# Optimization experiments

Hardware: AMD Instinct MI355X
Metric: run time of the kernel (lower is better)

The kernel has to match this reference:

```python
"""Hybrid autoregressive decoder trunk: DEPTH interleaved layers alternating a GLA
(gated linear attention, chunked) token mixer and an HGRN2 (gated linear recurrence with
state expansion) token mixer. Every layer also runs a 4-head cross-attention into 256
memory tokens as a parallel head group of the same sub-layer. Each layer is followed by a
squared-ReLU MLP. Pre-RMSNorm everywhere, plain residual adds, one final RMSNorm.

Inputs:  x   (BATCH, SEQ, D_MODEL) float32
         mem (BATCH, MEM_LEN, D_MODEL) float32
         per-layer parameters (see setup_inputs)
Output:  (BATCH, SEQ, D_MODEL)
"""
import jax, jax.numpy as jnp
from jax import lax
import numpy as np

D_MODEL = 1024
BATCH = 4
SEQ = 8192
DEPTH = 4

MEM_LEN = 256
N_MIXERS = 2
CHUNK = 64
NORM_EPS = 1e-6
GLA_HEADS = 4
GLA_DK = (D_MODEL // 2) // GLA_HEADS
GLA_DV = D_MODEL // GLA_HEADS
GLA_GATE_RANK = 16
GLA_TAU = 16.0
HGRN_EXPAND = 128
HGRN_HEADS = D_MODEL // HGRN_EXPAND
HGRN_DF = HGRN_EXPAND
HGRN_FDIM = HGRN_HEADS * HGRN_DF
HGRN_DI = D_MODEL // HGRN_HEADS
XA_HEADS = 4
XA_DH = 128
XA_DIM = XA_HEADS * XA_DH
MLP_HIDDEN = 4 * D_MODEL
MIX_OUT_DIM = D_MODEL + XA_DIM
GLA_SPLITS = (GLA_HEADS * GLA_DK, GLA_HEADS * GLA_DK, GLA_HEADS * GLA_DV, GLA_GATE_RANK, D_MODEL, XA_DIM)
HGRN_SPLITS = (HGRN_FDIM, HGRN_FDIM, D_MODEL, D_MODEL, XA_DIM)
GLA_IN_DIM = sum(GLA_SPLITS)
HGRN_IN_DIM = sum(HGRN_SPLITS)


def rms_norm(x, gain):
    x32 = x.astype(jnp.float32)
    y = x32 * lax.rsqrt(jnp.mean(x32 * x32, axis=-1, keepdims=True) + NORM_EPS)
    return (y * gain.astype(jnp.float32)).astype(x.dtype)


def split_cols(a, sizes):
    idx = [int(v) for v in np.cumsum(sizes)[:-1]]
    return jnp.split(a, idx, axis=-1)


def chunked_gated_linear_attention(q, k, v, log_decay):
    """Causal recurrence S_t = diag(exp(log_decay_t)) S_{t-1} + k_t^T v_t, o_t = q_t S_t.
    q, k, log_decay: (B, T, H, dk); v: (B, T, H, dv); returns (B, T, H, dv) float32.
    Chunkwise form: intra-chunk exact masked decays, inter-chunk state carried by lax.scan."""
    B, T, H, dk = q.shape
    dv = v.shape[-1]
    n = T // CHUNK

    def to_chunks(a):
        return a.astype(jnp.float32).reshape(B, n, CHUNK, H, a.shape[-1]).transpose(1, 0, 3, 2, 4)

    causal = jnp.tril(jnp.ones((CHUNK, CHUNK), dtype=bool))[None, None, :, :, None]

    def step(S, inp):
        qb, kb, vb, gb = inp
        b = jnp.cumsum(gb, axis=2)
        rel = jnp.exp(jnp.where(causal, b[:, :, :, None, :] - b[:, :, None, :, :], -jnp.inf))
        attn = jnp.einsum('bhtd,bhsd,bhtsd->bhts', qb, kb, rel)
        o = (jnp.einsum('bhtd,bhdv->bhtv', qb * jnp.exp(b), S)
             + jnp.einsum('bhts,bhsv->bhtv', attn, vb))
        b_last = b[:, :, -1, :]
        S = (jnp.exp(b_last)[..., None] * S
             + jnp.einsum('bhsd,bhsv->bhdv', kb * jnp.exp(b_last[:, :, None, :] - b), vb))
        return S, o

    S0 = jnp.zeros((B, H, dk, dv), jnp.float32)
    _, o = lax.scan(step, S0, (to_chunks(q), to_chunks(k), to_chunks(v), to_chunks(log_decay)))
    return o.transpose(1, 0, 3, 2, 4).reshape(B, T, H, dv)


def gla_branch(h, w_in, w_gate2, b_gate, out_gain):
    """GLA token mixer. Returns (mixer values (B,T,D_MODEL), memory queries (B,T,XA_DIM))."""
    B, T, _ = h.shape
    q, k, v, g_lr, r, xq = split_cols(h @ w_in, GLA_SPLITS)
    q = q.reshape(B, T, GLA_HEADS, GLA_DK) * (GLA_DK ** -0.5)
    k = k.reshape(B, T, GLA_HEADS, GLA_DK)
    v = v.reshape(B, T, GLA_HEADS, GLA_DV)
    z = (g_lr @ w_gate2 + b_gate).astype(jnp.float32)
    log_alpha = (jax.nn.log_sigmoid(z) / GLA_TAU).reshape(B, T, GLA_HEADS, GLA_DK)
    o = chunked_gated_linear_attention(q, k, v, log_alpha)
    o = rms_norm(o, out_gain) * jax.nn.silu(r.astype(jnp.float32)).reshape(B, T, GLA_HEADS, GLA_DV)
    return o.reshape(B, T, D_MODEL).astype(h.dtype), xq


def hgrn2_branch(h, w_in, lower_bound, out_gain):
    """HGRN2 token mixer with forget-gate lower bound. Returns (values, memory queries)."""
    B, T, _ = h.shape
    q, f, i, g, xq = split_cols(h @ w_in, HGRN_SPLITS)
    q = jax.nn.silu(q).reshape(B, T, HGRN_HEADS, HGRN_DF) * (HGRN_DF ** -0.5)
    lb = lower_bound.astype(jnp.float32)
    forget = lb + (1.0 - lb) * jax.nn.sigmoid(f.astype(jnp.float32))
    k = (1.0 - forget).reshape(B, T, HGRN_HEADS, HGRN_DF)
    log_f = jnp.log(forget).reshape(B, T, HGRN_HEADS, HGRN_DF)
    i = i.reshape(B, T, HGRN_HEADS, HGRN_DI)
    o = chunked_gated_linear_attention(q, k, i, log_f)
    o = rms_norm(o, out_gain) * jax.nn.silu(g.astype(jnp.float32)).reshape(B, T, HGRN_HEADS, HGRN_DI)
    return o.reshape(B, T, D_MODEL).astype(h.dtype), xq


def memory_cross_attention(xq, m, w_kv):
    """4-head softmax cross-attention from every position into the memory tokens.
    xq: (B,T,XA_DIM); m: normed memory (B,MEM_LEN,D_MODEL). Returns (B,T,XA_DIM)."""
    B, T, _ = xq.shape
    km, vm = split_cols(m @ w_kv, (XA_DIM, XA_DIM))
    qh = xq.reshape(B, T, XA_HEADS, XA_DH)
    km = km.reshape(B, -1, XA_HEADS, XA_DH)
    vm = vm.reshape(B, -1, XA_HEADS, XA_DH)
    scores = jnp.einsum('bthd,bmhd->bhtm', qh, km).astype(jnp.float32) * (XA_DH ** -0.5)
    p = jax.nn.softmax(scores, axis=-1).astype(vm.dtype)
    out = jnp.einsum('bhtm,bmhd->bthd', p, vm)
    return out.reshape(B, T, XA_DIM)


def sq_relu_mlp(h, w_up, w_down):
    u = jax.nn.relu(h @ w_up)
    return (u * u) @ w_down


def setup_inputs(seed: int = 0) -> dict:
    key = jax.random.key(seed)
    ks = jax.random.split(key, 20)
    n_gla = len(range(0, DEPTH, N_MIXERS))
    n_hgrn = len(range(1, DEPTH, N_MIXERS))
    f32 = jnp.float32

    def w(k, shape, fan_in):
        return jax.random.normal(k, shape, f32) * (fan_in ** -0.5)

    def gain(k, shape):
        return 1.0 + 0.02 * jax.random.normal(k, shape, f32)

    return {
        "x": jax.random.normal(ks[0], (BATCH, SEQ, D_MODEL), f32),
        "mem": jax.random.normal(ks[1], (BATCH, MEM_LEN, D_MODEL), f32),
        "norm_mix": gain(ks[2], (DEPTH, D_MODEL)),
        "norm_mem": gain(ks[3], (DEPTH, D_MODEL)),
        "w_kv": w(ks[4], (DEPTH, D_MODEL, 2 * XA_DIM), D_MODEL),
        "w_out": w(ks[5], (DEPTH, MIX_OUT_DIM, D_MODEL), MIX_OUT_DIM),
        "norm_mlp": gain(ks[6], (DEPTH, D_MODEL)),
        "w_up": w(ks[7], (DEPTH, D_MODEL, MLP_HIDDEN), D_MODEL),
        "w_down": w(ks[8], (DEPTH, MLP_HIDDEN, D_MODEL), MLP_HIDDEN),
        "gla_w_in": w(ks[9], (n_gla, D_MODEL, GLA_IN_DIM), D_MODEL),
        "gla_w_gate2": w(ks[10], (n_gla, GLA_GATE_RANK, GLA_HEADS * GLA_DK), GLA_GATE_RANK),
        "gla_b_gate": 0.1 * jax.random.normal(ks[11], (n_gla, GLA_HEADS * GLA_DK), f32),
        "gla_out_gain": gain(ks[12], (n_gla, GLA_DV)),
        "hgrn_w_in": w(ks[13], (n_hgrn, D_MODEL, HGRN_IN_DIM), D_MODEL),
        "hgrn_lower_bounds": 0.1 * jax.random.normal(ks[14], (DEPTH, HGRN_FDIM), f32),
        "hgrn_out_gain": gain(ks[15], (n_hgrn, HGRN_DI)),
        "final_norm": gain(ks[16], (D_MODEL,)),
    }


def reference(x, mem, norm_mix, norm_mem, w_kv, w_out, norm_mlp, w_up, w_down,
              gla_w_in, gla_w_gate2, gla_b_gate, gla_out_gain,
              hgrn_w_in, hgrn_lower_bounds, hgrn_out_gain, final_norm):
    p = jax.nn.softmax(hgrn_lower_bounds.astype(jnp.float32), axis=0)
    lower_bounds = jnp.cumsum(p, axis=0) - p[0]

    for i in range(DEPTH):
        j = i // N_MIXERS
        h = rms_norm(x, norm_mix[i])
        m = rms_norm(mem, norm_mem[i])
        if i % N_MIXERS == 0:
            y_mix, xq = gla_branch(h, gla_w_in[j], gla_w_gate2[j], gla_b_gate[j], gla_out_gain[j])
        else:
            y_mix, xq = hgrn2_branch(h, hgrn_w_in[j], lower_bounds[i], hgrn_out_gain[j])
        y_mem = memory_cross_attention(xq, m, w_kv[i])
        x = x + jnp.concatenate([y_mix, y_mem.astype(y_mix.dtype)], axis=-1) @ w_out[i]
        x = x + sq_relu_mlp(rms_norm(x, norm_mlp[i]), w_up[i], w_down[i])
    return rms_norm(x, final_norm)
```

## Files before the change

### kernel.hip

```cpp
#include <hip/hip_runtime.h>
#include <hip/hip_cooperative_groups.h>
#include <cstdio>
#include <cstdint>
namespace cg = cooperative_groups;

#ifndef EXP
#define EXP 0
#endif
#ifndef ONE_LAUNCH
#define ONE_LAUNCH 1
#endif

namespace pg8 {
#define PG8_LAS __attribute__((address_space(3)))
typedef unsigned short bf16_t;
typedef short bf16x8 __attribute__((ext_vector_type(8)));
typedef float f32x4 __attribute__((ext_vector_type(4)));
typedef unsigned u32x4 __attribute__((ext_vector_type(4)));
typedef unsigned u32x2 __attribute__((ext_vector_type(2)));
constexpr int BM = 256, BK = 64, HALF = 128, HTB = HALF * BK * 2, STAGE_BYTES = 8 * HTB, NXCD = 8, WGM = 8;

__host__ __device__ __forceinline__ int lds_byte(int r, int c) { const int st = (r >> 4) * 2 + (c >> 5), rr = r & 15, cc = c & 31, ob = rr * 64 + cc * 2; return st * 1024 + (ob ^ (((ob >> 9) & 1) << 5)); }
__host__ __device__ __forceinline__ void stage_rc(int b, int& R, int& C) { const int st = b / 1024, sb = b % 1024, swz = sb ^ (((sb >> 9) & 1) << 5); R = (st >> 1) * 16 + swz / 64; C = (st & 1) * 32 + (swz % 64) / 2; }
__host__ __device__ __forceinline__ int perm32(int rho) { const int n = rho >> 4, i = rho & 15; return 8 * (i >> 2) + 4 * n + (i & 3); }
// ... 32 lines not shown
    if (MODE == 1) return fsilu(v);
    if (MODE == 2) { const float z = v + a; const float ls = fminf(z, 0.f) - __logf(1.0f + __expf(-fabsf(z))); return ls * 0.0625f; }
    if (MODE == 3) { const float sg = fsigmoid(v); return __logf(a + (1.0f - a) * sg); }
    if (MODE == 4) return fsilu(v) * 0.08838834764831845f;
    if (MODE == 5) { const float r = fmaxf(v, 0.f); return r * r; }
    return v;
}
struct EpiAll {
    static constexpr bool AFTER_DRAIN = false;
    int kind, ldc, hgrn, M;
    bf16_t* O;
    const float* ss;
    const float* aux;
    const float* xin;
    float* xout;
    template <int MODE> __device__ __forceinline__ void body_proj(const f32x4 (&acc)[2][2][4][2], const Unit& u, int wr, int wc, int fr, int fq) const {
        const int row0 = u.pm * BM + wr * 64 + fr, col0 = u.pn * BM + wc * 32 + 8 * fq;
        f32x4 av[2][2];
#pragma unroll
        for (int bj = 0; bj < 2; ++bj)
#pragma unroll
            for (int n = 0; n < 2; ++n) av[bj][n] = (MODE == 2 || MODE == 3) ? *(const f32x4*)(aux + (col0 - 1024) + bj * HALF + 4 * n) : (f32x4){0.f, 0.f, 0.f, 0.f};
#pragma unroll
        for (int ai = 0; ai < 2; ++ai)
#pragma unroll
            for (int m = 0; m < 4; ++m) { const int row = row0 + ai * HALF + m * 16; const float rstd = row_rstd(ss, M, row, fq, fq * 16 + fr); bf16_t* rowp = O + (size_t)row * ldc + col0;
#pragma unroll
                for (int bj = 0; bj < 2; ++bj) { f32x4 v0 = acc[ai][bj][m][0] * rstd, v1 = acc[ai][bj][m][1] * rstd;
#pragma unroll
                    for (int j = 0; j < 4; ++j) { v0[j] = proj_act<MODE>(v0[j], av[bj][0][j]); v1[j] = proj_act<MODE>(v1[j], av[bj][1][j]); }
                    u32x4 w; w.x = cvt_pk_bf16(v0[0], v0[1]); w.y = cvt_pk_bf16(v0[2], v0[3]); w.z = cvt_pk_bf16(v1[0], v1[1]); w.w = cvt_pk_bf16(v1[2], v1[3]);
                    *(u32x4*)(rowp + bj * HALF) = w; } }
    }
    __device__ __forceinline__ void body_res(const f32x4 (&acc)[2][2][4][2], const Unit& u, int wr, int wc, int fr, int fq) const {
        const int row0 = u.pm * BM + wr * 64 + fr, col0 = u.pn * BM + wc * 32 + 4 * fq; float* ssw = (float*)ss;
#pragma unroll
        for (int ai = 0; ai < 2; ++ai)
#pragma unroll
            for (int m = 0; m < 4; ++m) { const int row = row0 + ai * HALF + m * 16; const size_t off = (size_t)row * 1024 + col0; float s = 0.f;
#pragma unroll
                for (int bj = 0; bj < 2; ++bj)
#pragma unroll
                    for (int n = 0; n < 2; ++n) { const f32x4 o = *(const f32x4*)(xin + off + bj * HALF + n * 16) + acc[ai][bj][m][n];
                        *(f32x4*)(xout + off + bj * HALF + n * 16) = o; s += (o[0] * o[0] + o[1] * o[1]) + (o[2] * o[2] + o[3] * o[3]);
                        u32x2 w; w.x = cvt_pk_bf16(o[0], o[1]); w.y = cvt_pk_bf16(o[2], o[3]); *(u32x2*)(O + off + bj * HALF + n * 16) = w; }
                s += shx(s, 16, fq * 16 + fr); s += shx(s, 32, fq * 16 + fr);
                if (fq == 0) ssw[(size_t)(u.pn * 4 + wc) * M + row] = s; }
    }
    __device__ __forceinline__ void body_kv(const f32x4 (&acc)[2][2][4][2], const Unit& u, int wr, int wc, int fr, int fq) const {
        const int row0 = u.pm * BM + wr * 64 + fr, layer = u.pn >> 2, cl0 = (u.pn & 3) * BM + wc * 32 + 4 * fq; bf16_t* VMT = (bf16_t*)xout;
#pragma unroll
        for (int ai = 0; ai < 2; ++ai)
#pragma unroll
            for (int m = 0; m < 4; ++m) { const int row = row0 + ai * HALF + m * 16; const float rstd = rsqrtf(ss[row] * (1.0f / 1024.0f) + 1e-6f);
#pragma unroll
                for (int bj = 0; bj < 2; ++bj)
#pragma unroll
                    for (int n = 0; n < 2; ++n) { const f32x4 o = acc[ai][bj][m][n] * rstd; const int cl = cl0 + bj * HALF + n * 16;
                        if (cl < 512) { u32x2 w; w.x = cvt_pk_bf16(o[0], o[1]); w.y = cvt_pk_bf16(o[2], o[3]); *(u32x2*)(O + ((size_t)layer * 1024 + row) * 512 + cl) = w; }
                        else { const unsigned lo = cvt_pk_bf16(o[0], o[1]), hi = cvt_pk_bf16(o[2], o[3]); bf16_t* d = VMT + ((size_t)(layer * 4 + (row >> 8)) * 512 + (cl - 512)) * 256 + (row & 255);
                            d[0] = (bf16_t)(lo & 0xffff); d[256] = (bf16_t)(lo >> 16); d[512] = (bf16_t)(hi & 0xffff); d[768] = (bf16_t)(hi >> 16); } } }
    }
    __device__ __forceinline__ void operator()(const f32x4 (&acc)[2][2][4][2], const Unit& u, int wr, int wc, int fr, int fq) const {
        if (kind == 0) {
            int mode;
            if (!hgrn) mode = (u.pn >= 4 && u.pn < 6) ? 2 : ((u.pn >= 6 && u.pn < 10) ? 1 : 0);
            else mode = u.pn < 4 ? 4 : (u.pn < 8 ? 3 : (u.pn < 12 ? 1 : 0));
            if (mode == 0) body_proj<0>(acc, u, wr, wc, fr, fq); else if (mode == 1) body_proj<1>(acc, u, wr, wc, fr, fq); else if (mode == 2) body_proj<2>(acc, u, wr, wc, fr, fq);
            else if (mode == 3) body_proj<3>(acc, u, wr, wc, fr, fq); else body_proj<4>(acc, u, wr, wc, fr, fq);
        } else if (kind == 1) body_proj<5>(acc, u, wr, wc, fr, fq);
        else if (kind == 2) body_res(acc, u, wr, wc, fr, fq);
        else body_kv(acc, u, wr, wc, fr, fq);
    }
};

template <class Epi, class Sched, bool ALIGN_EPI = false, bool SP2 = false>
__device__ __forceinline__ void gemm_phase(PG8_LAS unsigned char* lds, const Gemm g, const Sched& S, const Epi& E, const int tid) {
    const int wid = __builtin_amdgcn_readfirstlane(tid >> 6), lane = tid & 63, wr = wid >> 2, wc = wid & 3, fr = lane & 15, fq = lane >> 4;
    const int K = g.K, nt = K / BK;
    unsigned voffA[2], voffB[2];
#pragma unroll
    for (int i = 0; i < 2; ++i) { int R, C; stage_rc(tid * 16 + i * 8192, R, C); const int Rb = g.perm ? ((R & ~31) + perm32(R & 31)) : R;
        voffA[i] = (unsigned)(R * g.lda + C) * 2u; voffB[i] = (unsigned)(Rb * K + C) * 2u; }
    const size_t kstep = (size_t)(BK * 2);
    const size_t hstepA = (size_t)HALF * g.lda * 2, hstepB = (size_t)HALF * K * 2;
    const size_t tstepA = 2 * hstepA, tstepB = 2 * hstepB;
    const unsigned ldsw = (unsigned)wid * 1024u;
    const int aoff = lds_byte(wr * 64 + fr, fq * 8), boff = lds_byte(wc * 32 + fr, fq * 8);
#define PG8_SA(b, h) (((b) * 2 + (h)) * HTB)
#define PG8_SB(b, h) ((4 + (b) * 2 + (h)) * HTB)
#define PG8_STAGE(bufoff, gbase, voff) do { _Pragma("unroll") for (int _i = 0; _i < 2; ++_i) \
        __builtin_amdgcn_global_load_lds((const unsigned*)((const char*)(gbase) + (voff)[_i]), (PG8_LAS unsigned*)(lds + (bufoff) + ldsw + _i * 8192), 16, 0, 0); } while (0)
#define PG8_LDA(dst, b, h) do { _Pragma("unroll") for (int m = 0; m < 4; ++m) _Pragma("unroll") for (int k = 0; k < 2; ++k) dst[m][k] = *(const PG8_LAS bf16x8*)(lds + PG8_SA(b, h) + aoff + m * 2048 + k * 1024); } while (0)
#define PG8_LDB(dst, b, h) do { _Pragma("unroll") for (int n = 0; n < 2; ++n) _Pragma("unroll") for (int k = 0; k < 2; ++k) dst[n][k] = *(const PG8_LAS bf16x8*)(lds + PG8_SB(b, h) + boff + n * 2048 + k * 1024); } while (0)
#define PG8_MMA(ai, bj, At, Bt) do { __builtin_amdgcn_s_setprio(1); _Pragma("unroll") for (int m = 0; m < 4; ++m) _Pragma("unroll") for (int n = 0; n < 2; ++n) _Pragma("unroll") for (int k = 0; k < 2; ++k) \
        acc[ai][bj][m][n] = __builtin_amdgcn_mfma_f32_16x16x32_bf16(Bt[n][k], At[m][k], acc[ai][bj][m][n], 0, 0, 0); __builtin_amdgcn_s_setprio(0); } while (0)
#define PG8_WAIT_V(n) asm volatile("s_waitcnt vmcnt(" #n ")" ::: "memory")
#define PG8_WAIT_L(n) asm volatile("s_waitcnt lgkmcnt(" #n ")" ::: "memory")
#define PG8_BAR __builtin_amdgcn_s_barrier()
#define PG8_SCHED __builtin_amdgcn_sched_barrier(0)
    Unit cur, nxt; int ui = 0;
    if (!S.next(0, cur)) return;
    f32x4 acc[2][2][4][2];
#pragma unroll
// ... 237 lines not shown
            SEG(wd, D, FF, 0, 1024, Wdn, 0, (const float*)nullptr, 0, 0, 1.f)
            { const int kb = r >> 3, cb = r & 7, k = kb * 64 + lane; const float* g2 = Pp->gla_w_gate2 + (size_t)j * 16 * 512 + cb * 64;
              const f32x4* wr4 = (const f32x4*)(wi + (size_t)k * 3600 + 2048); const f32x4 w0 = wr4[0], w1 = wr4[1], w2 = wr4[2], w3 = wr4[3]; const float gk = gmix[k];
              for (int c = 0; c < 64; ++c) { float s = 0.f;
#pragma unroll
                  for (int q = 0; q < 4; ++q) { s += w0[q] * g2[q * 512 + c]; s += w1[q] * g2[(4 + q) * 512 + c]; s += w2[q] * g2[(8 + q) * 512 + c]; s += w3[q] * g2[(12 + q) * 512 + c]; }
                  Win[(size_t)(1024 + cb * 64 + c) * D + k] = (bf16)f2bf(s * gk); } }
        }
    } else {
        const float* wi = Pp->hgrn_w_in + (size_t)j * D * 4608; const float* og = Pp->hgrn_out_gain + (size_t)j * 128;
        const int total = 16 * (32 + 32 + 32 + 32 + 16) + 24 * 32 + 16 * 128 + 64 * 32;
        for (int it = gw; it < total; it += ngw) { int r = it;
            SEG(wi, 4608, D, 0, 1024, Win, 0, gmix, 1023, D, 1.f)
            SEG(wi, 4608, D, 1024, 1024, Win, 1024, gmix, 1023, D, 1.f)
            SEG(wi, 4608, D, 2048, 1024, Win, 3072, gmix, 1023, D, 1.f)
            SEG(wi, 4608, D, 3072, 1024, Win, 2048, gmix, 1023, D, 1.f)
            SEG(wi, 4608, D, 4096, 512, Win, 4096, gmix, 1023, D, QS)
            SEG(wo, D, KOUT, 0, 1024, Wout, 0, og, 127, 1024, 1.f)
            SEG(wu, FF, D, 0, 4096, Wup, 0, gmlp, 1023, D, 1.f)
            { const int nblk_ = 32; transpose_item(wd, D, FF, 0, Wdn, 0, (const float*)nullptr, 0, 0, 1.f, scr, r, nblk_, lane); }
        }
    }
}
template <class PT> __device__ __forceinline__ void prologue(PT Pp, LAS unsigned char* lds, int gw, int ngw, int wave, int lane) {
    convert_layer(Pp, 0, lds, gw, ngw, wave, lane);
    { LAS float* scr = (LAS float*)(lds + wave * 16384); bf16* Wkv = (bf16*)(Pp->ws + WS_WKV);
      const int per = 16 * 32, total = 4 * per;
      for (int it = gw; it < total; it += ngw) { const int L = it / per, r = it % per;
          transpose_item(Pp->w_kv + (size_t)L * D * 1024, 1024, D, 0, Wkv + (size_t)L * 1024 * D, 0, Pp->norm_mem + (size_t)L * D, 1023, D, 1.f, scr, r, 32, lane); } }
    { float* LB = (float*)(Pp->ws + WS_LB);
      for (int c = gw * 64 + lane; c < 1024; c += ngw * 64) { const float v0 = Pp->hgrn_lb[c], v1 = Pp->hgrn_lb[1024 + c], v2 = Pp->hgrn_lb[2048 + c], v3 = Pp->hgrn_lb[3072 + c];
          const float mx = fmaxf(fmaxf(v0, v1), fmaxf(v2, v3)); const float e0 = expf(v0 - mx), e1 = expf(v1 - mx), e2 = expf(v2 - mx), e3 = expf(v3 - mx); const float inv = 1.0f / (e0 + e1 + e2 + e3);
          LB[c] = 0.f; LB[1024 + c] = e1 * inv; LB[2048 + c] = (e1 + e2) * inv; LB[3072 + c] = (e1 + e2 + e3) * inv; } }
    bf16* XB = (bf16*)(Pp->ws + WS_XB); float* SS = (float*)(Pp->ws + WS_SS); bf16* MB = (bf16*)(Pp->ws + WS_MEMB); float* SSM = (float*)(Pp->ws + WS_SSM);
    for (int m = gw; m < M + MROWS; m += ngw) {
        const bool ism = m >= M; const int row = ism ? m - M : m;
        const f32x4* xr = (const f32x4*)((ism ? Pp->mem : Pp->x) + (size_t)row * D) + lane; unsigned long long* o8 = (unsigned long long*)((ism ? MB : XB) + (size_t)row * D) + lane;
        float s = 0.f;
#pragma unroll
        for (int j = 0; j < 4; ++j) { const f32x4 v = xr[64 * j]; s += (v.x * v.x + v.y * v.y) + (v.z * v.z + v.w * v.w); o8[64 * j] = (unsigned long long)pk2(v.x, v.y) | ((unsigned long long)pk2(v.z, v.w) << 32); }
        s = wave_sum(s, lane);
        if (ism) { if (lane == 0) SSM[row] = s; }
        else if (lane < 16) SS[(size_t)lane * M + row] = lane == 0 ? s : 0.f;
    }
}
constexpr int KT_STR = 144;
constexpr int QS_STR = 272;
constexpr int VS_STR = 528;
constexpr int L_TOT = 0;
constexpr int L_LA = 2048;
constexpr int L_QS = L_LA + 64 * QS_STR;
constexpr int L_KS = L_QS + 64 * QS_STR;
constexpr int L_VS = L_KS + 64 * QS_STR;
constexpr int L_VT = L_VS + 64 * VS_STR;
constexpr int L_KT = L_VT + 256 * KT_STR;
constexpr int L_AT = L_KT;
constexpr int L_RED = L_KT + 128 * KT_STR;
static_assert(L_RED + 2048 <= LDS_BYTES - 64, "mixer LDS map");

template <int DV>
__device__ __forceinline__ void load_raw_v(const bf16* base, int ld, int vcol, int tid, u32x4 (&rv)[DV / 64]) {
#pragma unroll
    for (int i = 0; i < DV / 64; ++i) { const int c = tid + i * NT, row = c / (DV / 8), part = c % (DV / 8); rv[i] = *(const u32x4*)(base + (size_t)row * ld + vcol + part * 8); }
}
template <int DV>
__device__ __forceinline__ void store_raw_v(LAS unsigned char* lds, int tid, const u32x4 (&rv)[DV / 64]) {
#pragma unroll
// ... 59 lines not shown
        { unsigned w[8];
#pragma unroll
          for (int i = 0; i < 8; ++i) w[i] = pk2(kv[2 * i] * __expf(-bb[2 * i]), kv[2 * i + 1] * __expf(-bb[2 * i + 1]));
          LAS u32x4* dst = (LAS u32x4*)(lds + L_KT + d * KT_STR + rg * 32);
          dst[0] = (u32x4){w[0], w[1], w[2], w[3]}; dst[1] = (u32x4){w[4], w[5], w[6], w[7]}; }
        if (rg == 0) DEC[(size_t)u * 128 + d] = __expf(blast);
        __syncthreads();
        f32x4 acc[8][NTW];
#pragma unroll
        for (int mt = 0; mt < 8; ++mt)
#pragma unroll
            for (int nt = 0; nt < NTW; ++nt) acc[mt][nt] = (f32x4){0.f, 0.f, 0.f, 0.f};
#pragma unroll
        for (int kk = 0; kk < 2; ++kk) {
            bf16x8 bfr[NTW];
#pragma unroll
            for (int nt = 0; nt < NTW; ++nt) bfr[nt] = *(const LAS bf16x8*)(lds + L_VT + ((wave * NTW + nt) * 16 + l15) * KT_STR + (kk * 32 + 8 * g) * 2);
#pragma unroll
            for (int mt = 0; mt < 8; ++mt) { const bf16x8 afr = *(const LAS bf16x8*)(lds + L_KT + (mt * 16 + l15) * KT_STR + (kk * 32 + 8 * g) * 2);
#pragma unroll
                for (int nt = 0; nt < NTW; ++nt) acc[mt][nt] = MFMA16(afr, bfr[nt], acc[mt][nt]); }
        }
#pragma unroll
        for (int mt = 0; mt < 8; ++mt)
#pragma unroll
            for (int nt = 0; nt < NTW; ++nt) asm volatile("s_nop 7\n\ts_nop 7" : "+v"(acc[mt][nt]));
#pragma unroll
        for (int nt = 0; nt < NTW; ++nt) { bf16* gp = GS + ((size_t)u * DV + (wave * NTW + nt) * 16 + l15) * 128 + 4 * g;
#pragma unroll
            for (int mt = 0; mt < 8; ++mt) { u32x2 w; w.x = pk2(acc[mt][nt][0], acc[mt][nt][1]); w.y = pk2(acc[mt][nt][2], acc[mt][nt][3]); *(u32x2*)(gp + mt * 16) = w; } }
    }
    __syncthreads();
}
template <int DV, bool HGRN>
__device__ __forceinline__ void pass_b(bf16* GS, const float* DEC, int G, int bid, const int tid) {
    constexpr int H = HGRN ? 8 : 4, E = DV * 128, E4 = E / 4;
    const int nthreads = G * NT;
    for (int i = bid * NT + tid; i < BATCH * H * E4; i += nthreads) {
        const int bh = i / E4, e = (i % E4) * 4, d = e & 127;
        float S0 = 0.f, S1 = 0.f, S2 = 0.f, S3 = 0.f;
        u32x2* gp = (u32x2*)(GS + (size_t)bh * NCH * E + e); const f32x4* dp = (const f32x4*)(DEC + (size_t)bh * NCH * 128 + d);
        for (int n0 = 0; n0 < NCH; n0 += 8) {
            u32x2 gv[8]; f32x4 dv[8];
#pragma unroll
            for (int q = 0; q < 8; ++q) { gv[q] = gp[(size_t)(n0 + q) * (E / 4)]; dv[q] = dp[(size_t)(n0 + q) * 32]; }
#pragma unroll
            for (int q = 0; q < 8; ++q) {
                u32x2 o; o.x = pk2(S0, S1); o.y = pk2(S2, S3); gp[(size_t)(n0 + q) * (E / 4)] = o;
                S0 = dv[q].x * (S0 + __uint_as_float(gv[q].x << 16)); S1 = dv[q].y * (S1 + __uint_as_float(gv[q].x & 0xffff0000u));
                S2 = dv[q].z * (S2 + __uint_as_float(gv[q].y << 16)); S3 = dv[q].w * (S3 + __uint_as_float(gv[q].y & 0xffff0000u)); }
        }
    }
}
template <int DV, bool HGRN>
__device__ __forceinline__ void pass_c(LAS unsigned char* lds, bf16* proj, const bf16* GS, int G, int bid, const int tid) {
    constexpr int H = HGRN ? 8 : 4, LD = HGRN ? HGRN_N : GLA_N, MTW = DV / 128, NU = BATCH * H * NCH;
    const int lane = tid & 63, wave = tid >> 6, g = lane >> 4, l15 = lane & 15, d = tid & 127, rg = tid >> 7;
    const int v0 = wave * MTW * 16;
    u32x4 rla[2], rq[2], rk[2], rv[DV / 64];
    int u = bid;
    if (u < NU) { const int b = u / (H * NCH), h = (u / NCH) % H, n = u % NCH; const bf16* base = proj + (size_t)(b * T + n * CH) * LD;
        load_raw128(base, LD, 1024 + h * 128, tid, rla); load_raw128(base, LD, h * 128, tid, rq); if (!HGRN) load_raw128(base, LD, 512 + h * 128, tid, rk); load_raw_v<DV>(base, LD, (HGRN ? 3072 : 2560) + h * DV, tid, rv); }
    for (; u < NU; u += G) {
        const int b = u / (H * NCH), h = (u / NCH) % H, n = u % NCH;
        bf16* base = proj + (size_t)(b * T + n * CH) * LD;
        const int vcol = (HGRN ? 3072 : 2560) + h * DV, gcol = (HGRN ? 2048 : 1536) + h * DV;
        store_raw128(lds, L_LA, tid, rla); store_raw128(lds, L_QS, tid, rq); if (!HGRN) store_raw128(lds, L_KS, tid, rk); store_raw_v<DV>(lds, tid, rv);
        __syncthreads();
        bf16x8 sfr[4][MTW];
#pragma unroll
        for (int kk = 0; kk < 4; ++kk)
#pragma unroll
            for (int mt = 0; mt < MTW; ++mt) sfr[kk][mt] = *(const bf16x8*)(GS + ((size_t)u * DV + v0 + mt * 16 + l15) * 128 + kk * 32 + 8 * g);
        { const int un = u + G; if (un < NU) { const int b2 = un / (H * NCH), h2 = (un / NCH) % H, n2 = un % NCH; const bf16* nb = proj + (size_t)(b2 * T + n2 * CH) * LD;
            load_raw128(nb, LD, 1024 + h2 * 128, tid, rla); load_raw128(nb, LD, h2 * 128, tid, rq); if (!HGRN) load_raw128(nb, LD, 512 + h2 * 128, tid, rk); load_raw_v<DV>(nb, LD, (HGRN ? 3072 : 2560) + h2 * DV, tid, rv); } }
        float bb[16], kv[16], blast;
        cumsum_local(lds, d, rg, bb);
#pragma unroll
        for (int i = 0; i < 16; ++i) kv[i] = HGRN ? (1.0f - __expf(bb[i])) : bf2f(*(const LAS bf16*)(lds + L_KS + (rg * 16 + i) * QS_STR + d * 2));
        cumsum_scan(lds, d, rg, bb);
        transpose_v<DV>(lds, tid);
        __syncthreads();
        cumsum_finish(lds, d, rg, bb, blast);
#pragma unroll
        for (int i = 0; i < 16; ++i) { const int s = rg * 16 + i; LAS bf16* qa = (LAS bf16*)(lds + L_QS + s * QS_STR + d * 2); LAS bf16* ka = (LAS bf16*)(lds + L_KS + s * QS_STR + d * 2);
            const float q = bf2f(*qa); *qa = (bf16)f2bf(q * __expf(bb[i])); *ka = (bf16)f2bf(kv[i] * __expf(-bb[i])); }
        __syncthreads();
// ... 22 lines not shown
#pragma unroll
            for (int nt = 0; nt < 4; ++nt) { const bf16x8 bfr = *(const LAS bf16x8*)(lds + L_QS + (nt * 16 + l15) * QS_STR + (kk * 32 + 8 * g) * 2);
#pragma unroll
                for (int mt = 0; mt < MTW; ++mt) acc[mt][nt] = MFMA16(sfr[kk][mt], bfr, acc[mt][nt]); }
        }
#pragma unroll
        for (int kk = 0; kk < 2; ++kk) {
            bf16x8 afr[MTW];
#pragma unroll
            for (int mt = 0; mt < MTW; ++mt) afr[mt] = *(const LAS bf16x8*)(lds + L_VT + (v0 + mt * 16 + l15) * KT_STR + (kk * 32 + 8 * g) * 2);
#pragma unroll
            for (int nt = 0; nt < 4; ++nt) { const bf16x8 bfr = *(const LAS bf16x8*)(lds + L_AT + (nt * 16 + l15) * KT_STR + (kk * 32 + 8 * g) * 2);
#pragma unroll
                for (int mt = 0; mt < MTW; ++mt) acc[mt][nt] = MFMA16(afr[mt], bfr, acc[mt][nt]); }
        }
        LAS float* red = (LAS float*)(lds + L_RED);
#pragma unroll
        for (int nt = 0; nt < 4; ++nt) { float p = 0.f;
#pragma unroll
            for (int mt = 0; mt < MTW; ++mt) p += (acc[mt][nt][0] * acc[mt][nt][0] + acc[mt][nt][1] * acc[mt][nt][1]) + (acc[mt][nt][2] * acc[mt][nt][2] + acc[mt][nt][3] * acc[mt][nt][3]);
            p += pg8::shx(p, 16, lane); p += pg8::shx(p, 32, lane);
            if (g == 0) red[wave * 64 + nt * 16 + l15] = p; }
        __syncthreads();
#pragma unroll
        for (int nt = 0; nt < 4; ++nt) { const int t = nt * 16 + l15; float s = 0.f;
#pragma unroll
            for (int w = 0; w < 8; ++w) s += red[w * 64 + t];
            const float rstd = rsqrtf(s * (1.0f / DV) + EPS);
            bf16* rowp = base + (size_t)t * LD;
#pragma unroll
            for (int mt = 0; mt < MTW; ++mt) { const int v = v0 + mt * 16 + 4 * g; const u32x2 gg = gt[nt][mt];
                u32x2 w; w.x = pk2(acc[mt][nt][0] * rstd * __uint_as_float(gg.x << 16), acc[mt][nt][1] * rstd * __uint_as_float(gg.x & 0xffff0000u));
                w.y = pk2(acc[mt][nt][2] * rstd * __uint_as_float(gg.y << 16), acc[mt][nt][3] * rstd * __uint_as_float(gg.y & 0xffff0000u));
                *(u32x2*)(rowp + vcol + v) = w; } }
    }
    __syncthreads();
}
constexpr int KL_STR = 272, VL_STR = 528, L_KL = 0, L_VL = 256 * KL_STR;
static_assert(L_VL + 128 * VL_STR <= LDS_BYTES, "xattn LDS map");
template <bool DRY = false>
__device__ __forceinline__ void xattn(LAS unsigned char* lds, bf16* proj, int LD, int xcol, const bf16* KM, const bf16* VMT, int G, int bid, const int tid) {
    const int lane = tid & 63, wave = tid >> 6, g = lane >> 4, l15 = lane & 15;
    for (int w = bid; w < 256; w += G) {
        const int pair = w >> 4, sub = w & 15, b = pair >> 2, h = pair & 3;
        __syncthreads();
#pragma unroll
        for (int i = 0; i < 8; ++i) { const int c = tid + i * NT, m = c >> 4, part = c & 15;
            *(LAS u32x4*)(lds + L_KL + m * KL_STR + part * 16) = *(const u32x4*)(KM + (size_t)(b * 256 + m) * 512 + h * 128 + part * 8); }
#pragma unroll
        for (int i = 0; i < 8; ++i) { const int c = tid + i * NT, dd = c >> 5, part = c & 31;
            *(LAS u32x4*)(lds + L_VL + dd * VL_STR + part * 16) = *(const u32x4*)(VMT + ((size_t)b * 512 + h * 128 + dd) * 256 + part * 8); }
        __syncthreads();
        for (int tile = 0; tile < 4; ++tile) {
            const int r0 = b * T + (sub * 4 + tile) * 128 + wave * 16;
            bf16* qp = proj + (size_t)(r0 + l15) * LD + xcol + h * 128;
            bf16x8 qf[4];
#pragma unroll
            for (int kk = 0; kk < 4; ++kk) qf[kk] = *(const bf16x8*)(qp + kk * 32 + 8 * g);
            f32x4 sc[16];
#pragma unroll
            for (int mt = 0; mt < 16; ++mt) { f32x4 c = (f32x4){0.f, 0.f, 0.f, 0.f};
#pragma unroll
                for (int kk = 0; kk < 4; ++kk) { const bf16x8 afr = *(const LAS bf16x8*)(lds + L_KL + (mt * 16 + l15) * KL_STR + (kk * 32 + 8 * g) * 2); c = MFMA16(afr, qf[kk], c); }
                sc[mt] = c; }
            float mx = -1e30f;
#pragma unroll
            for (int mt = 0; mt < 16; ++mt) mx = fmaxf(mx, fmaxf(fmaxf(sc[mt][0], sc[mt][1]), fmaxf(sc[mt][2], sc[mt][3])));
            mx = fmaxf(mx, pg8::shx(mx, 16, lane)); mx = fmaxf(mx, pg8::shx(mx, 32, lane));
            float sum = 0.f;
#pragma unroll
            for (int mt = 0; mt < 16; ++mt) {
#pragma unroll
                for (int j = 0; j < 4; ++j) { const float p = __expf(sc[mt][j] - mx); sc[mt][j] = p; sum += p; } }
            sum += pg8::shx(sum, 16, lane); sum += pg8::shx(sum, 32, lane);
            const float inv = 1.0f / sum;
            f32x4 oa[8];
#pragma unroll
            for (int dt = 0; dt < 8; ++dt) oa[dt] = (f32x4){0.f, 0.f, 0.f, 0.f};
#pragma unroll
            for (int kb = 0; kb < 8; ++kb) {
                union { bf16x8 v; unsigned u[4]; } pb;
                pb.u[0] = pk2(sc[2 * kb][0], sc[2 * kb][1]); pb.u[1] = pk2(sc[2 * kb][2], sc[2 * kb][3]); pb.u[2] = pk2(sc[2 * kb + 1][0], sc[2 * kb + 1][1]); pb.u[3] = pk2(sc[2 * kb + 1][2], sc[2 * kb + 1][3]);
#pragma unroll
                for (int dt = 0; dt < 8; ++dt) { union { bf16x8 v; u32x2 h[2]; } pa; const LAS unsigned char* vp = lds + L_VL + (dt * 16 + l15) * VL_STR + (kb * 32 + 4 * g) * 2;
                    pa.h[0] = *(const LAS u32x2*)vp; pa.h[1] = *(const LAS u32x2*)(vp + 32); oa[dt] = MFMA16(pa.v, pb.v, oa[dt]); }
            }
#pragma unroll
            for (int dt = 0; dt < 8; ++dt) { u32x2 o; o.x = pk2(oa[dt][0] * inv, oa[dt][1] * inv); o.y = pk2(oa[dt][2] * inv, oa[dt][3] * inv); if (!DRY || o.x == 0x12345678u) *(u32x2*)(qp + dt * 16 + 4 * g) = o; }
        }
    }
    __syncthreads();
}
__device__ __forceinline__ void final_norm(float* out, const float* SS, const float* gain, int gw, int ngw, int lane) {
    f32x4 gv[4];
#pragma unroll
    for (int j = 0; j < 4; ++j) gv[j] = ((const f32x4*)gain)[lane + 64 * j];
    for (int m = gw; m < M; m += ngw) {
        float s = lane < 16 ? SS[(size_t)lane * M + m] : 0.f; s = wave_sum(s, lane);
        const float rstd = rsqrtf(s * (1.0f / D) + EPS);
        f32x4* xr = (f32x4*)(out + (size_t)m * D) + lane;
#pragma unroll
        for (int j = 0; j < 4; ++j) { f32x4 v = xr[64 * j]; v = v * rstd * gv[j]; xr[64 * j] = v; }
    }
}

struct Args { Ptrs P; int ph_lo, ph_hi; };
constexpr int N_PHASES = 2 + 7 * DEPTH;
__global__ void __launch_bounds__(NT, 2) fwd_kernel(Args a) {
    extern __shared__ __attribute__((aligned(16))) unsigned char lds_raw[];
#if ONE_LAUNCH
    cg::grid_group grid = cg::this_grid();
    { volatile LAS unsigned* st = (volatile LAS unsigned*)((LAS unsigned char*)lds_raw + LDS_BARST); int t0_ = threadIdx.x; if (t0_ == 0) { st[0] = 0u; st[1] = 0u; } __syncthreads();
      (void)xcd_barrier_post((unsigned*)(a.P.ws + WS_CTL), st, t0_); }
#define SEAM() do { XcdBarrier xb_; xb_.bar = (unsigned*)(ws + WS_CTL); xb_.x = xb_xcc_id(); xb_.st = (volatile LAS unsigned*)(lds + LDS_BARST); xcd_barrier(xb_, tid); if (ph == 0) grid.sync(); } while (0)
#else
#define SEAM() do {} while (0)
#endif
    const int ph_lo = a.ph_lo, ph_hi = a.ph_hi;
    const int wave0 = __builtin_amdgcn_readfirstlane(threadIdx.x >> 6);
    for (int ph = ph_lo; ph < ph_hi; ++ph) {
        const __attribute__((address_space(4))) Args* ap = (const __attribute__((address_space(4))) Args*)__builtin_amdgcn_kernarg_segment_ptr();
        asm volatile("" : "+s"(ap));
        int zero_ = 0; asm volatile("" : "+v"(zero_));
        int tid = wave0 * 64 + (int)__builtin_amdgcn_mbcnt_hi(~0u, __builtin_amdgcn_mbcnt_lo(~0u, (unsigned)zero_)); asm volatile("" : "+v"(tid));
        LAS unsigned char* lds = (LAS unsigned char*)lds_raw;
        const int lane = tid & 63, wave = __builtin_amdgcn_readfirstlane(tid >> 6);
        int G = gridDim.x, bid = blockIdx.x; asm volatile("" : "+s"(G), "+s"(bid));
        const int gw = bid * NWAVES + wave, ngw = G * NWAVES;
        unsigned char* ws = ap->P.ws;
        float* SS = (float*)(ws + WS_SS); bf16* XB = (bf16*)(ws + WS_XB); bf16* GS = (bf16*)(ws + WS_XB); bf16* PROJ = (bf16*)(ws + WS_PROJ);
        int ngemm = 0;
        int L = 0, sp = 0; bool hg = false;
        if (ph == 0) { prologue(&ap->P, lds, gw, ngw, wave, lane); }
        else if (ph == N_PHASES - 1) { final_norm(ap->P.out, SS, ap->P.final_norm, gw, ngw, lane); }
        else {
            L = (ph - 1) / 7; sp = (ph - 1) % 7; hg = (L & 1);
            const int LD = hg ? HGRN_N : GLA_N;
            if (sp == 0) ngemm = (L == 0) ? 2 : 1;
            else if (sp == 1) {
                float* DEC = (float*)(ws + WS_DEC);
                if (hg) pass_a<128, true>(lds, PROJ, GS, DEC, G, bid, tid); else pass_a<256, false>(lds, PROJ, GS, DEC, G, bid, tid);
                xattn(lds, PROJ, LD, hg ? 4096 : 3584, (const bf16*)(ws + WS_KM) + (size_t)L * 1024 * 512, (const bf16*)(ws + WS_VMT) + (size_t)L * 4 * 512 * 256, G, bid, tid);
                if (L + 1 < DEPTH) { convert_layer(&ap->P, L + 1, lds, gw, ngw, wave, lane); }
            } else if (sp == 2) {
                const float* DEC = (const float*)(ws + WS_DEC);
                if (hg) pass_b<128, true>(GS, DEC, G, bid, tid); else pass_b<256, false>(GS, DEC, G, bid, tid);
            } else if (sp == 3) {
                if (hg) pass_c<128, true>(lds, PROJ, GS, G, bid, tid); else pass_c<256, false>(lds, PROJ, GS, G, bid, tid);
            } else ngemm = 1;
            if (EXP == 2 && (sp == 0 || sp == 5)) ngemm += 8;
        }
        for (int rep = 0; rep < (ngemm & 7) * (ngemm >= 8 ? 2 : 1); ++rep) {
            unsigned char* wb = ws + WS_WT + (size_t)(L & 1) * WT_BUF;
            const int LD = hg ? HGRN_N : GLA_N;
            pg8::Gemm g; pg8::EpiAll E; E.hgrn = hg ? 1 : 0; E.M = M; E.aux = nullptr; E.xin = nullptr; E.xout = nullptr;
            if (sp == 0 && (ngemm & 7) == 2 && (rep & 7) == 0 && rep < 8) {
                g.A = (const bf16*)(ws + WS_MEMB); g.Bt = (const bf16*)(ws + WS_WKV); g.M = MROWS; g.N = 4096; g.K = D; g.lda = D; g.perm = 0;
                E.kind = 3; E.ldc = 0; E.O = (bf16*)(ws + WS_KM); E.ss = (const float*)(ws + WS_SSM); E.xout = (float*)(ws + WS_VMT);
            } else if (sp == 0) {
                g.A = XB; g.Bt = (const bf16*)(wb + WT_IN); g.M = M; g.N = LD; g.K = D; g.lda = D; g.perm = 1;
                E.kind = 0; E.ldc = LD; E.O = PROJ; E.ss = SS; E.aux = hg ? (const float*)(ws + WS_LB) + (size_t)L * 1024 : ap->P.gla_b_gate + (size_t)(L >> 1) * 512;
            } else if (sp == 4) {
                g.A = PROJ + (hg ? 3072 : 2560); g.Bt = (const bf16*)(wb + WT_OUT); g.M = M; g.N = D; g.K = KOUT; g.lda = LD; g.perm = 0;
                E.kind = 2; E.ldc = D; E.O = XB; E.ss = SS; E.xin = (L == 0) ? ap->P.x : ap->P.out; E.xout = ap->P.out;
            } else if (sp == 5) {
                g.A = XB; g.Bt = (const bf16*)(wb + WT_UP); g.M = M; g.N = FF; g.K = D; g.lda = D; g.perm = 1;
                E.kind = 1; E.ldc = FF; E.O = PROJ; E.ss = SS;
            } else {
                g.A = PROJ; g.Bt = (const bf16*)(wb + WT_DOWN); g.M = M; g.N = D; g.K = FF; g.lda = FF; g.perm = 0;
                E.kind = 2; E.ldc = D; E.O = XB; E.ss = SS; E.xin = ap->P.out; E.xout = ap->P.out;
            }
            pg8::StaticOrder S; S.init(g.M, g.N, G, bid);
            pg8::gemm_phase<pg8::EpiAll, pg8::StaticOrder, true, true>(lds, g, S, E, tid);
        }
        if (ph + 1 < ph_hi) { SEAM(); }
    }
}

extern "C" void kernel_launch(void* const* d_in, const int* in_sizes, int n_in, void* d_out, int out_size, void* d_ws, size_t ws_size, hipStream_t stream) {
    static int grid = 0;
    if (grid == 0) {
        if (n_in != 17 || out_size != M * D || ws_size < WS_END) { fprintf(stderr, "kernel_launch: unexpected shapes (n_in %d out %d ws %zu)\n", n_in, out_size, ws_size); grid = -1; return; }
        int dev = 0, cus = 0, per_cu = 0;
        hipGetDevice(&dev); hipDeviceGetAttribute(&cus, hipDeviceAttributeMultiprocessorCount, dev);
        if (hipFuncSetAttribute((const void*)fwd_kernel, hipFuncAttributeMaxDynamicSharedMemorySize, LDS_BYTES) != hipSuccess) { fprintf(stderr, "kernel_launch: hipFuncSetAttribute failed\n"); grid = -1; return; }
        if (hipOccupancyMaxActiveBlocksPerMultiprocessor(&per_cu, (const void*)fwd_kernel, NT, LDS_BYTES) != hipSuccess || per_cu < 1) { fprintf(stderr, "kernel_launch: occupancy query says %d\n", per_cu); per_cu = 1; }
        (void)hipGetLastError();
        grid = cus * per_cu;
        if (grid > 256) grid = 256;
        grid = (grid / 16) * 16;
        fprintf(stderr, "kernel_launch: grid %d (cus %d per_cu %d)\n", grid, cus, per_cu);
    }
    if (grid <= 0) return;
#if ONE_LAUNCH
    if (hipMemsetAsync((char*)d_ws + WS_CTL, 0, CTL_BYTES, stream) != hipSuccess) { fprintf(stderr, "kernel_launch: memset failed\n"); return; }
#endif
    Args a{};
    const float** pp = (const float**)&a.P;
    for (int i = 0; i < 17; ++i) pp[i] = (const float*)d_in[i];
    a.P.out = (float*)d_out; a.P.ws = (unsigned char*)d_ws;
#if ONE_LAUNCH
    a.ph_lo = 0; a.ph_hi = N_PHASES;
    void* args[] = {&a};
    hipError_t e = hipLaunchCooperativeKernel((const void*)fwd_kernel, dim3(grid), dim3(NT), args, LDS_BYTES, stream);
    if (e != hipSuccess) fprintf(stderr, "kernel_launch: cooperative launch failed: %s (grid %d)\n", hipGetErrorString(e), grid);
#else
    for (int ph = 0; ph < N_PHASES; ++ph) { a.ph_lo = ph; a.ph_hi = ph + 1; hipLaunchKernelGGL(fwd_kernel, dim3(grid), dim3(NT), LDS_BYTES, stream, a); }
#endif
// ... 2 lines not shown
```

Measured before the change: 5.595 ms.

## Keep residual stream in bf16 in the output buffer instead of fp32

The residual stream is now stored only as bf16, in place in the output buffer. Each residual GEMM epilogue reads the bf16 residual, adds the accumulator and writes bf16 back, replacing the fp32 read, fp32 write and separate bf16 copy. The sum of squares for the next RMSNorm is computed from the rounded bf16 values, and the final norm reads a bf16 copy from workspace. This cuts residual memory traffic in the four residual epilogues, but accumulating the residual in bf16 across layers adds rounding error. Several EXP-gated probe paths (dry-run passes, duplicate phases and seams) are also added but are off by default.

```diff
diff --git a/kernel.hip b/kernel.hip
--- a/kernel.hip
+++ b/kernel.hip
@@ -88,8 +88,8 @@
                     u32x4 w; w.x = cvt_pk_bf16(v0[0], v0[1]); w.y = cvt_pk_bf16(v0[2], v0[3]); w.z = cvt_pk_bf16(v1[0], v1[1]); w.w = cvt_pk_bf16(v1[2], v1[3]);
                     *(u32x4*)(rowp + bj * HALF) = w; } }
     }
-    __device__ __forceinline__ void body_res(const f32x4 (&acc)[2][2][4][2], const Unit& u, int wr, int wc, int fr, int fq) const {
-        const int row0 = u.pm * BM + wr * 64 + fr, col0 = u.pn * BM + wc * 32 + 4 * fq; float* ssw = (float*)ss;
+    template <bool F32IN> __device__ __forceinline__ void body_res(const f32x4 (&acc)[2][2][4][2], const Unit& u, int wr, int wc, int fr, int fq) const {
+        const int row0 = u.pm * BM + wr * 64 + fr, col0 = u.pn * BM + wc * 32 + 4 * fq; float* ssw = (float*)ss; bf16_t* XO = (bf16_t*)xout;
 #pragma unroll
         for (int ai = 0; ai < 2; ++ai)
 #pragma unroll
@@ -97,9 +97,13 @@
 #pragma unroll
                 for (int bj = 0; bj < 2; ++bj)
 #pragma unroll
-                    for (int n = 0; n < 2; ++n) { const f32x4 o = *(const f32x4*)(xin + off + bj * HALF + n * 16) + acc[ai][bj][m][n];
-                        *(f32x4*)(xout + off + bj * HALF + n * 16) = o; s += (o[0] * o[0] + o[1] * o[1]) + (o[2] * o[2] + o[3] * o[3]);
-                        u32x2 w; w.x = cvt_pk_bf16(o[0], o[1]); w.y = cvt_pk_bf16(o[2], o[3]); *(u32x2*)(O + off + bj * HALF + n * 16) = w; }
+                    for (int n = 0; n < 2; ++n) { f32x4 o;
+                        if (F32IN) o = *(const f32x4*)(xin + off + bj * HALF + n * 16);
+                        else { const u32x2 xw = *(const u32x2*)(O + off + bj * HALF + n * 16); o = (f32x4){__uint_as_float(xw.x << 16), __uint_as_float(xw.x & 0xffff0000u), __uint_as_float(xw.y << 16), __uint_as_float(xw.y & 0xffff0000u)}; }
+                        o = o + acc[ai][bj][m][n];
+                        u32x2 w; w.x = cvt_pk_bf16(o[0], o[1]); w.y = cvt_pk_bf16(o[2], o[3]); *(u32x2*)(XO + off + bj * HALF + n * 16) = w;
+                        const float r0 = __uint_as_float(w.x << 16), r1 = __uint_as_float(w.x & 0xffff0000u), r2 = __uint_as_float(w.y << 16), r3 = __uint_as_float(w.y & 0xffff0000u);
+                        s += (r0 * r0 + r1 * r1) + (r2 * r2 + r3 * r3); }
                 s += shx(s, 16, fq * 16 + fr); s += shx(s, 32, fq * 16 + fr);
                 if (fq == 0) ssw[(size_t)(u.pn * 4 + wc) * M + row] = s; }
     }
@@ -125,7 +129,7 @@
             if (mode == 0) body_proj<0>(acc, u, wr, wc, fr, fq); else if (mode == 1) body_proj<1>(acc, u, wr, wc, fr, fq); else if (mode == 2) body_proj<2>(acc, u, wr, wc, fr, fq);
             else if (mode == 3) body_proj<3>(acc, u, wr, wc, fr, fq); else body_proj<4>(acc, u, wr, wc, fr, fq);
         } else if (kind == 1) body_proj<5>(acc, u, wr, wc, fr, fq);
-        else if (kind == 2) body_res(acc, u, wr, wc, fr, fq);
+        else if (kind == 2) { if (xin) body_res<true>(acc, u, wr, wc, fr, fq); else body_res<false>(acc, u, wr, wc, fr, fq); }
         else body_kv(acc, u, wr, wc, fr, fq);
     }
 };
@@ -429,7 +433,7 @@
       for (int c = gw * 64 + lane; c < 1024; c += ngw * 64) { const float v0 = Pp->hgrn_lb[c], v1 = Pp->hgrn_lb[1024 + c], v2 = Pp->hgrn_lb[2048 + c], v3 = Pp->hgrn_lb[3072 + c];
           const float mx = fmaxf(fmaxf(v0, v1), fmaxf(v2, v3)); const float e0 = expf(v0 - mx), e1 = expf(v1 - mx), e2 = expf(v2 - mx), e3 = expf(v3 - mx); const float inv = 1.0f / (e0 + e1 + e2 + e3);
           LB[c] = 0.f; LB[1024 + c] = e1 * inv; LB[2048 + c] = (e1 + e2) * inv; LB[3072 + c] = (e1 + e2 + e3) * inv; } }
-    bf16* XB = (bf16*)(Pp->ws + WS_XB); float* SS = (float*)(Pp->ws + WS_SS); bf16* MB = (bf16*)(Pp->ws + WS_MEMB); float* SSM = (float*)(Pp->ws + WS_SSM);
+    bf16* XB = (bf16*)Pp->out; float* SS = (float*)(Pp->ws + WS_SS);     bf16* MB = (bf16*)(Pp->ws + WS_MEMB); float* SSM = (float*)(Pp->ws + WS_SSM);
     for (int m = gw; m < M + MROWS; m += ngw) {
         const bool ism = m >= M; const int row = ism ? m - M : m;
         const f32x4* xr = (const f32x4*)((ism ? Pp->mem : Pp->x) + (size_t)row * D) + lane; unsigned long long* o8 = (unsigned long long*)((ism ? MB : XB) + (size_t)row * D) + lane;
@@ -555,7 +559,7 @@
     }
     __syncthreads();
 }
-template <int DV, bool HGRN>
+template <int DV, bool HGRN, bool DRY = false>
 __device__ __forceinline__ void pass_b(bf16* GS, const float* DEC, int G, int bid, const int tid) {
     constexpr int H = HGRN ? 8 : 4, E = DV * 128, E4 = E / 4;
     const int nthreads = G * NT;
@@ -569,13 +573,13 @@
             for (int q = 0; q < 8; ++q) { gv[q] = gp[(size_t)(n0 + q) * (E / 4)]; dv[q] = dp[(size_t)(n0 + q) * 32]; }
 #pragma unroll
             for (int q = 0; q < 8; ++q) {
-                u32x2 o; o.x = pk2(S0, S1); o.y = pk2(S2, S3); gp[(size_t)(n0 + q) * (E / 4)] = o;
+                u32x2 o; o.x = pk2(S0, S1); o.y = pk2(S2, S3); if (!DRY || o.x == 0x12345678u) gp[(size_t)(n0 + q) * (E / 4)] = o;
                 S0 = dv[q].x * (S0 + __uint_as_float(gv[q].x << 16)); S1 = dv[q].y * (S1 + __uint_as_float(gv[q].x & 0xffff0000u));
                 S2 = dv[q].z * (S2 + __uint_as_float(gv[q].y << 16)); S3 = dv[q].w * (S3 + __uint_as_float(gv[q].y & 0xffff0000u)); }
         }
     }
 }
-template <int DV, bool HGRN>
+template <int DV, bool HGRN, bool DRY = false>
 __device__ __forceinline__ void pass_c(LAS unsigned char* lds, bf16* proj, const bf16* GS, int G, int bid, const int tid) {
     constexpr int H = HGRN ? 8 : 4, LD = HGRN ? HGRN_N : GLA_N, MTW = DV / 128, NU = BATCH * H * NCH;
     const int lane = tid & 63, wave = tid >> 6, g = lane >> 4, l15 = lane & 15, d = tid & 127, rg = tid >> 7;
@@ -664,7 +668,7 @@
             for (int mt = 0; mt < MTW; ++mt) { const int v = v0 + mt * 16 + 4 * g; const u32x2 gg = gt[nt][mt];
                 u32x2 w; w.x = pk2(acc[mt][nt][0] * rstd * __uint_as_float(gg.x << 16), acc[mt][nt][1] * rstd * __uint_as_float(gg.x & 0xffff0000u));
                 w.y = pk2(acc[mt][nt][2] * rstd * __uint_as_float(gg.y << 16), acc[mt][nt][3] * rstd * __uint_as_float(gg.y & 0xffff0000u));
-                *(u32x2*)(rowp + vcol + v) = w; } }
+                if (!DRY || w.x == 0x12345678u) *(u32x2*)(rowp + vcol + v) = w; } }
     }
     __syncthreads();
 }
@@ -723,16 +727,17 @@
     }
     __syncthreads();
 }
-__device__ __forceinline__ void final_norm(float* out, const float* SS, const float* gain, int gw, int ngw, int lane) {
+__device__ __forceinline__ void final_norm(float* out, const bf16* XB, const float* SS, const float* gain, int gw, int ngw, int lane) {
     f32x4 gv[4];
 #pragma unroll
     for (int j = 0; j < 4; ++j) gv[j] = ((const f32x4*)gain)[lane + 64 * j];
     for (int m = gw; m < M; m += ngw) {
         float s = lane < 16 ? SS[(size_t)lane * M + m] : 0.f; s = wave_sum(s, lane);
         const float rstd = rsqrtf(s * (1.0f / D) + EPS);
-        f32x4* xr = (f32x4*)(out + (size_t)m * D) + lane;
-#pragma unroll
-        for (int j = 0; j < 4; ++j) { f32x4 v = xr[64 * j]; v = v * rstd * gv[j]; xr[64 * j] = v; }
+        const u32x2* xr = (const u32x2*)(XB + (size_t)m * D) + lane; f32x4* orow = (f32x4*)(out + (size_t)m * D) + lane;
+#pragma unroll
+        for (int j = 0; j < 4; ++j) { const u32x2 xw = xr[64 * j]; f32x4 v = (f32x4){__uint_as_float(xw.x << 16), __uint_as_float(xw.x & 0xffff0000u), __uint_as_float(xw.y << 16), __uint_as_float(xw.y & 0xffff0000u)};
+            orow[64 * j] = v * rstd * gv[j]; }
     }
 }
 
@@ -760,24 +765,39 @@
         int G = gridDim.x, bid = blockIdx.x; asm volatile("" : "+s"(G), "+s"(bid));
         const int gw = bid * NWAVES + wave, ngw = G * NWAVES;
         unsigned char* ws = ap->P.ws;
-        float* SS = (float*)(ws + WS_SS); bf16* XB = (bf16*)(ws + WS_XB); bf16* GS = (bf16*)(ws + WS_XB); bf16* PROJ = (bf16*)(ws + WS_PROJ);
+        float* SS = (float*)(ws + WS_SS); bf16* XB = (bf16*)ap->P.out; bf16* GS = (bf16*)(ws + WS_XB); bf16* X2 = (bf16*)(ws + WS_XB); bf16* PROJ = (bf16*)(ws + WS_PROJ);
         int ngemm = 0;
         int L = 0, sp = 0; bool hg = false;
         if (ph == 0) { prologue(&ap->P, lds, gw, ngw, wave, lane); }
-        else if (ph == N_PHASES - 1) { final_norm(ap->P.out, SS, ap->P.final_norm, gw, ngw, lane); }
+        else if (ph == N_PHASES - 1) { final_norm(ap->P.out, X2, SS, ap->P.final_norm, gw, ngw, lane); }
         else {
             L = (ph - 1) / 7; sp = (ph - 1) % 7; hg = (L & 1);
             const int LD = hg ? HGRN_N : GLA_N;
             if (sp == 0) ngemm = (L == 0) ? 2 : 1;
             else if (sp == 1) {
                 float* DEC = (float*)(ws + WS_DEC);
+#if EXP == 3
                 if (hg) pass_a<128, true>(lds, PROJ, GS, DEC, G, bid, tid); else pass_a<256, false>(lds, PROJ, GS, DEC, G, bid, tid);
+#endif
+                if (hg) pass_a<128, true>(lds, PROJ, GS, DEC, G, bid, tid); else pass_a<256, false>(lds, PROJ, GS, DEC, G, bid, tid);
+#if EXP == 5
+                xattn<true>(lds, PROJ, LD, hg ? 4096 : 3584, (const bf16*)(ws + WS_KM) + (size_t)L * 1024 * 512, (const bf16*)(ws + WS_VMT) + (size_t)L * 4 * 512 * 256, G, bid, tid);
+#endif
+#if EXP == 6
+                if (L + 1 < DEPTH) { convert_layer(&ap->P, L + 1, lds, gw, ngw, wave, lane); } __syncthreads();
+#endif
                 xattn(lds, PROJ, LD, hg ? 4096 : 3584, (const bf16*)(ws + WS_KM) + (size_t)L * 1024 * 512, (const bf16*)(ws + WS_VMT) + (size_t)L * 4 * 512 * 256, G, bid, tid);
                 if (L + 1 < DEPTH) { convert_layer(&ap->P, L + 1, lds, gw, ngw, wave, lane); }
             } else if (sp == 2) {
                 const float* DEC = (const float*)(ws + WS_DEC);
+#if EXP == 3
+                if (hg) pass_b<128, true, true>(GS, DEC, G, bid, tid); else pass_b<256, false, true>(GS, DEC, G, bid, tid);
+#endif
                 if (hg) pass_b<128, true>(GS, DEC, G, bid, tid); else pass_b<256, false>(GS, DEC, G, bid, tid);
             } else if (sp == 3) {
+#if EXP == 4
+                if (hg) pass_c<128, true, true>(lds, PROJ, GS, G, bid, tid); else pass_c<256, false, true>(lds, PROJ, GS, G, bid, tid);
+#endif
                 if (hg) pass_c<128, true>(lds, PROJ, GS, G, bid, tid); else pass_c<256, false>(lds, PROJ, GS, G, bid, tid);
             } else ngemm = 1;
             if (EXP == 2 && (sp == 0 || sp == 5)) ngemm += 8;
@@ -794,18 +814,21 @@
                 E.kind = 0; E.ldc = LD; E.O = PROJ; E.ss = SS; E.aux = hg ? (const float*)(ws + WS_LB) + (size_t)L * 1024 : ap->P.gla_b_gate + (size_t)(L >> 1) * 512;
             } else if (sp == 4) {
                 g.A = PROJ + (hg ? 3072 : 2560); g.Bt = (const bf16*)(wb + WT_OUT); g.M = M; g.N = D; g.K = KOUT; g.lda = LD; g.perm = 0;
-                E.kind = 2; E.ldc = D; E.O = XB; E.ss = SS; E.xin = (L == 0) ? ap->P.x : ap->P.out; E.xout = ap->P.out;
+                E.kind = 2; E.ldc = D; E.O = XB; E.ss = SS; E.xin = (L == 0) ? ap->P.x : nullptr; E.xout = (float*)XB;
             } else if (sp == 5) {
                 g.A = XB; g.Bt = (const bf16*)(wb + WT_UP); g.M = M; g.N = FF; g.K = D; g.lda = D; g.perm = 1;
                 E.kind = 1; E.ldc = FF; E.O = PROJ; E.ss = SS;
             } else {
                 g.A = PROJ; g.Bt = (const bf16*)(wb + WT_DOWN); g.M = M; g.N = D; g.K = FF; g.lda = FF; g.perm = 0;
-                E.kind = 2; E.ldc = D; E.O = XB; E.ss = SS; E.xin = ap->P.out; E.xout = ap->P.out;
+                E.kind = 2; E.ldc = D; E.O = XB; E.ss = SS; E.xout = (float*)((L == DEPTH - 1) ? X2 : XB);
             }
             pg8::StaticOrder S; S.init(g.M, g.N, G, bid);
             pg8::gemm_phase<pg8::EpiAll, pg8::StaticOrder, true, true>(lds, g, S, E, tid);
         }
         if (ph + 1 < ph_hi) { SEAM(); }
+#if EXP == 7
+        if (ph + 1 < ph_hi) { SEAM(); }
+#endif
     }
 }
 
```

New measurement: 5.313 ms. -5.0%, faster.
